# Kernel optimization log

Hardware: AMD Instinct MI355X
Metric: run time of the kernel (lower is better)

Reference implementation:

```python
"""Hybrid bidirectional encoder trunk: DEPTH post-norm DeepNorm layers applied to two request batches that share one set of weights.

Each layer:
  x <- LN(alpha * x + W_out @ concat(A(x), B(x), C(x)))
  x <- LN(alpha * x + SwiGLU(x))
A single combined input projection feeds three parallel head groups:
  A: chunked spatial gating (gMLP SGU), 4 channel groups x 64, full 128x128 position mixing inside each 128-token chunk
  B: differential attention, 4 heads (q/k: 2 x 64 per head, v: 128 per head), ALiBi |t-s| penalty on both softmax maps
  C: 2-D neighbourhood attention on a GRID_W-wide token grid, 4 heads x 64, window min(8,ROWS) x 16, learned 2-D relative bias
Inputs:  x_prompt (BATCH, SEQ, D_MODEL), x_sample (DEC_BATCH, DEC_SEQ, D_MODEL), then the weights
Outputs: (y_prompt (BATCH, SEQ, D_MODEL), y_sample (DEC_BATCH, DEC_SEQ, D_MODEL))
"""
import math
import jax
import jax.numpy as jnp
from jax import lax
import numpy as np

D_MODEL = 1024
BATCH = 8
SEQ = 2048
DEPTH = 2
DEC_BATCH = 16
DEC_SEQ = 4096

HEAD_DIM = 64
A_GROUPS = 4
A_WIDTH = A_GROUPS * HEAD_DIM
CHUNK = 128
B_HEADS = 4
B_WIDTH = B_HEADS * 2 * HEAD_DIM
C_HEADS = 4
C_WIDTH = C_HEADS * HEAD_DIM
MIX_WIDTH = A_WIDTH + B_WIDTH + C_WIDTH
IN_WIDTH = 2 * A_WIDTH + 3 * B_WIDTH + 3 * C_WIDTH
GRID_W = 64
NA_ROWS_MAX = 8
NA_COLS = 16
RPB_ROWS = 2 * NA_ROWS_MAX - 1
RPB_COLS = 2 * NA_COLS - 1
D_FF = ((8 * D_MODEL // 3 + 255) // 256) * 256
DEEPNORM_ALPHA = (2 * DEPTH) ** 0.25
DEEPNORM_BETA = (8 * DEPTH) ** -0.25
LN_EPS = 1e-5
Q_BLOCK = 128


def layer_norm(x, g, b):
    xf = x.astype(jnp.float32)
    mu = jnp.mean(xf, axis=-1, keepdims=True)
    xc = xf - mu
    var = jnp.mean(jnp.square(xc), axis=-1, keepdims=True)
    return (xc * lax.rsqrt(var + LN_EPS) * g + b).astype(x.dtype)


def rms_norm(x, g):
    xf = x.astype(jnp.float32)
    ms = jnp.mean(jnp.square(xf), axis=-1, keepdims=True)
    return (xf * lax.rsqrt(ms + LN_EPS) * g).astype(x.dtype)


def split_projection(h):
    sizes = [A_WIDTH, A_WIDTH, B_WIDTH, B_WIDTH, B_WIDTH, C_WIDTH, C_WIDTH, C_WIDTH]
    idx = np.cumsum(sizes)[:-1].tolist()
    return jnp.split(h, idx, axis=-1)


def spatial_gating(u, v, ln_g, ln_b, w_s, b_s):
    bsz, s, _ = u.shape
    v = layer_norm(v, ln_g, ln_b)
    vc = v.reshape(bsz, s // CHUNK, CHUNK, A_GROUPS, HEAD_DIM)
    mixed = jnp.einsum('gts,bnsgc->bntgc', w_s, vc) + jnp.transpose(b_s)[None, None, :, :, None]
    return u * mixed.reshape(bsz, s, A_WIDTH)


def differential_attention(q, k, v, lam, lam_init, subln_g):
    bsz, s = q.shape[0], q.shape[1]
    nb = s // Q_BLOCK
    scale = HEAD_DIM ** -0.5
    slopes = jnp.exp2(-8.0 * jnp.arange(1, B_HEADS + 1, dtype=jnp.float32) / B_HEADS)
    kpos = jnp.arange(s)
    qb = jnp.transpose((q * scale).reshape(bsz, nb, Q_BLOCK, B_HEADS, 2, HEAD_DIM), (1, 0, 2, 3, 4, 5))

    def block(args):
        qi, i = args
        sc = jnp.einsum('bqhcd,bkhcd->bchqk', qi, k, preferred_element_type=jnp.float32)
        qpos = i * Q_BLOCK + jnp.arange(Q_BLOCK)
        dist = jnp.abs(qpos[:, None] - kpos[None, :]).astype(jnp.float32)
        p = jax.nn.softmax(sc - slopes[:, None, None] * dist, axis=-1)
        attn = p[:, 0] - lam * p[:, 1]
        return jnp.einsum('bhqk,bkhe->bqhe', attn.astype(v.dtype), v)

    out = lax.map(block, (qb, jnp.arange(nb)))
    out = jnp.transpose(out, (1, 0, 2, 3, 4)).reshape(bsz, s, B_HEADS, 2 * HEAD_DIM)
    out = rms_norm(out, subln_g) * (1.0 - lam_init)
    return out.reshape(bsz, s, B_WIDTH)


def neighbourhood_attention(q, k, v, rpb):
    bsz, s = q.shape[0], q.shape[1]
    rows = s // GRID_W
    wr = min(NA_ROWS_MAX, rows)
    wc = NA_COLS
    scale = HEAD_DIM ** -0.5
    qg = jnp.transpose((q * scale).reshape(bsz, rows, GRID_W, C_HEADS, HEAD_DIM), (1, 0, 2, 3, 4))
    kg = k.reshape(bsz, rows, GRID_W, C_HEADS, HEAD_DIM)
    vg = v.reshape(bsz, rows, GRID_W, C_HEADS, HEAD_DIM)
    col = jnp.arange(GRID_W)
    col_start = jnp.clip(col - wc // 2, 0, GRID_W - wc)
    key_cols = col_start[:, None] + jnp.arange(wc)[None, :]
    col_off = key_cols - col[:, None] + (NA_COLS - 1)

    def row_block(args):
        qr, r = args
        r_start = jnp.clip(r - wr // 2, 0, rows - wr)
        kr = lax.dynamic_slice_in_dim(kg, r_start, wr, axis=1)
        vr = lax.dynamic_slice_in_dim(vg, r_start, wr, axis=1)
        kn = kr[:, :, key_cols]
        vn = vr[:, :, key_cols]
        row_off = r_start + jnp.arange(wr) - r + (NA_ROWS_MAX - 1)
        bias = rpb[:, row_off[:, None, None], col_off[None, :, :]]
        sc = jnp.einsum('bqhd,biqjhd->bhqij', qr, kn, preferred_element_type=jnp.float32)
        sc = sc + jnp.transpose(bias, (0, 2, 1, 3)).astype(jnp.float32)[None]
        p = jax.nn.softmax(sc.reshape(bsz, C_HEADS, GRID_W, wr * wc), axis=-1)
        p = p.reshape(bsz, C_HEADS, GRID_W, wr, wc)
        return jnp.einsum('bhqij,biqjhd->bqhd', p.astype(vn.dtype), vn)

    out = lax.map(row_block, (qg, jnp.arange(rows)))
    return jnp.transpose(out, (1, 0, 2, 3, 4)).reshape(bsz, s, C_WIDTH)


def token_mix(x, layer, w_in, w_out, a_ln_g, a_ln_b, a_w_s, a_b_s, lq1, lk1, lq2, lk2, subln_g, rpb):
    bsz, s, _ = x.shape
    h = x @ w_in
    a_u, a_v, b_q, b_k, b_v, c_q, c_k, c_v = split_projection(h)
    out_a = spatial_gating(jax.nn.gelu(a_u), jax.nn.gelu(a_v), a_ln_g, a_ln_b, a_w_s, a_b_s)
    lam_init = 0.8 - 0.6 * math.exp(-0.3 * layer)
    lam = (jnp.exp(jnp.sum(lq1.astype(jnp.float32) * lk1.astype(jnp.float32)))
           - jnp.exp(jnp.sum(lq2.astype(jnp.float32) * lk2.astype(jnp.float32))) + lam_init)
    out_b = differential_attention(
        b_q.reshape(bsz, s, B_HEADS, 2, HEAD_DIM),
        b_k.reshape(bsz, s, B_HEADS, 2, HEAD_DIM),
        b_v.reshape(bsz, s, B_HEADS, 2 * HEAD_DIM),
        lam, lam_init, subln_g)
    out_c = neighbourhood_attention(
        c_q.reshape(bsz, s, C_HEADS, HEAD_DIM),
        c_k.reshape(bsz, s, C_HEADS, HEAD_DIM),
        c_v.reshape(bsz, s, C_HEADS, HEAD_DIM), rpb)
    return jnp.concatenate([out_a, out_b, out_c], axis=-1) @ w_out


def swiglu(x, w_gate, w_up, w_down):
    return (jax.nn.silu(x @ w_gate) * (x @ w_up)) @ w_down


def trunk(x, w_in, w_out, a_ln_g, a_ln_b, a_w_s, a_b_s, b_lambda_q1, b_lambda_k1, b_lambda_q2,
          b_lambda_k2, b_subln_g, c_rpb, w_gate, w_up, w_down, ln_g, ln_b):
    for l in range(DEPTH):
        mix = token_mix(x, l, w_in[l], w_out[l], a_ln_g[l], a_ln_b[l], a_w_s[l], a_b_s[l],
                        b_lambda_q1[l], b_lambda_k1[l], b_lambda_q2[l], b_lambda_k2[l],
                        b_subln_g[l], c_rpb[l])
        x = layer_norm(DEEPNORM_ALPHA * x + mix, ln_g[l, 0], ln_b[l, 0])
        x = layer_norm(DEEPNORM_ALPHA * x + swiglu(x, w_gate[l], w_up[l], w_down[l]), ln_g[l, 1], ln_b[l, 1])
    return x


def setup_inputs(seed: int = 0) -> dict:
    key = jax.random.key(seed)
    ks = jax.random.split(key, 20)
    f32 = jnp.float32

    def nrm(k, shape, scale):
        return jax.random.normal(k, shape, f32) * scale

    x_prompt = nrm(ks[0], (BATCH, SEQ, D_MODEL), 1.0)
    x_sample = nrm(ks[1], (DEC_BATCH, DEC_SEQ, D_MODEL), 1.0)
    col_scale = jnp.concatenate([
        jnp.ones((2 * A_WIDTH + 2 * B_WIDTH,), f32),
        jnp.full((B_WIDTH,), DEEPNORM_BETA, f32),
        jnp.ones((2 * C_WIDTH,), f32),
        jnp.full((C_WIDTH,), DEEPNORM_BETA, f32)])
    w_in = nrm(ks[2], (DEPTH, D_MODEL, IN_WIDTH), D_MODEL ** -0.5) * col_scale
    w_out = nrm(ks[3], (DEPTH, MIX_WIDTH, D_MODEL), MIX_WIDTH ** -0.5 * DEEPNORM_BETA)
    a_ln_g = 1.0 + nrm(ks[4], (DEPTH, A_WIDTH), 0.02)
    a_ln_b = nrm(ks[5], (DEPTH, A_WIDTH), 0.02)
    a_w_s = nrm(ks[6], (DEPTH, A_GROUPS, CHUNK, CHUNK), CHUNK ** -0.5)
    a_b_s = 1.0 + nrm(ks[7], (DEPTH, A_GROUPS, CHUNK), 0.02)
    b_lambda_q1 = nrm(ks[8], (DEPTH, HEAD_DIM), 0.1)
    b_lambda_k1 = nrm(ks[9], (DEPTH, HEAD_DIM), 0.1)
    b_lambda_q2 = nrm(ks[10], (DEPTH, HEAD_DIM), 0.1)
    b_lambda_k2 = nrm(ks[11], (DEPTH, HEAD_DIM), 0.1)
    b_subln_g = 1.0 + nrm(ks[12], (DEPTH, 2 * HEAD_DIM), 0.02)
    c_rpb = nrm(ks[13], (DEPTH, C_HEADS, RPB_ROWS, RPB_COLS), 0.02)
    w_gate = nrm(ks[14], (DEPTH, D_MODEL, D_FF), D_MODEL ** -0.5 * DEEPNORM_BETA)
    w_up = nrm(ks[15], (DEPTH, D_MODEL, D_FF), D_MODEL ** -0.5 * DEEPNORM_BETA)
    w_down = nrm(ks[16], (DEPTH, D_FF, D_MODEL), D_FF ** -0.5 * DEEPNORM_BETA)
    ln_g = 1.0 + nrm(ks[17], (DEPTH, 2, D_MODEL), 0.02)
    ln_b = nrm(ks[18], (DEPTH, 2, D_MODEL), 0.02)
    return {'x_prompt': x_prompt, 'x_sample': x_sample, 'w_in': w_in, 'w_out': w_out,
            'a_ln_g': a_ln_g, 'a_ln_b': a_ln_b, 'a_w_s': a_w_s, 'a_b_s': a_b_s,
            'b_lambda_q1': b_lambda_q1, 'b_lambda_k1': b_lambda_k1,
            'b_lambda_q2': b_lambda_q2, 'b_lambda_k2': b_lambda_k2,
            'b_subln_g': b_subln_g, 'c_rpb': c_rpb,
            'w_gate': w_gate, 'w_up': w_up, 'w_down': w_down,
            'ln_g': ln_g, 'ln_b': ln_b}


def reference(x_prompt, x_sample, w_in, w_out, a_ln_g, a_ln_b, a_w_s, a_b_s, b_lambda_q1, b_lambda_k1,
              b_lambda_q2, b_lambda_k2, b_subln_g, c_rpb, w_gate, w_up, w_down, ln_g, ln_b):
    y_prompt = trunk(x_prompt, w_in, w_out, a_ln_g, a_ln_b, a_w_s, a_b_s, b_lambda_q1, b_lambda_k1,
                     b_lambda_q2, b_lambda_k2, b_subln_g, c_rpb, w_gate, w_up, w_down, ln_g, ln_b)
    y_sample = trunk(x_sample, w_in, w_out, a_ln_g, a_ln_b, a_w_s, a_b_s, b_lambda_q1, b_lambda_k1,
                     b_lambda_q2, b_lambda_k2, b_subln_g, c_rpb, w_gate, w_up, w_down, ln_g, ln_b)
    return (y_prompt, y_sample)
```

## Files before the change

### kernel.hip

```cpp
#include <hip/hip_runtime.h>
#include <hip/hip_cooperative_groups.h>
#include <cstdio>
#include <cstdint>
namespace cg = cooperative_groups;

__device__ __forceinline__ int fresh_tid() { int t = threadIdx.x; asm volatile("" : "+v"(t)); return t; }
namespace pg8 {
#define PG8_LAS __attribute__((address_space(3)))
typedef unsigned short bf16_t;
typedef short bf16x8 __attribute__((ext_vector_type(8)));
typedef float f32x4 __attribute__((ext_vector_type(4)));
typedef unsigned u32x4 __attribute__((ext_vector_type(4)));
constexpr int BM = 256, BK = 64, HALF = 128, HTB = HALF * BK * 2  , STAGE_BYTES = 8 * HTB, NXCD = 8, WGM = 8;

__host__ __device__ __forceinline__ int lds_byte(int r, int c) { const int st = (r >> 4) * 2 + (c >> 5), rr = r & 15, cc = c & 31, ob = rr * 64 + cc * 2; return st * 1024 + (ob ^ (((ob >> 9) & 1) << 5)); }
__host__ __device__ __forceinline__ void stage_rc(int b, int& R, int& C) { const int st = b / 1024, sb = b % 1024, swz = sb ^ (((sb >> 9) & 1) << 5); R = (st >> 1) * 16 + swz / 64; C = (st & 1) * 32 + (swz % 64) / 2; }
__host__ __device__ __forceinline__ int perm32(int rho) { const int n = rho >> 4, i = rho & 15; return 8 * (i >> 2) + 4 * n + (i & 3); }

struct Unit { int pm, pn; };
struct Gemm { const bf16_t* A; const bf16_t* Bt; int M, N, K; };

struct StaticOrder {
    int nM, nN, nwg, G, c;
    __host__ __device__ void init(int M, int N, int G_, int c_) { nM = M / BM; nN = N / BM; nwg = nM * nN; G = G_; c = c_; }
// ... 91 lines not shown
            PG8_WAIT_L(8); PG8_BAR; PG8_WAIT_L(0); PG8_MMA(0, 0, At, B0); PG8_BAR; PG8_SCHED;
            PG8_LDB(B1, 1, 1); PG8_STAGE(PG8_SB(1, 0), b3, voffB);
            PG8_BAR; PG8_WAIT_L(0); PG8_MMA(0, 1, At, B1); PG8_BAR;
            PG8_LDA(At, 1, 1); PG8_STAGE(PG8_SA(1, 0), a3, voffA);
            PG8_BAR; PG8_WAIT_L(0); PG8_MMA(1, 0, At, B0); PG8_BAR; PG8_SCHED;
            PG8_STAGE(PG8_SB(1, 1), b3 + hstep, voffB);
            PG8_WAIT_V(6); PG8_BAR; PG8_MMA(1, 1, At, B1); PG8_BAR;
            }
        }
        if constexpr (ALIGN_EPI) { if (wr == 0) PG8_BAR; }
        if constexpr (!Epi::AFTER_DRAIN) { E(acc, cur, wr, wc, fr, fq); S.done(cur); }
        if (!has_next) break;
#pragma unroll
        for (int a = 0; a < 2; ++a)
#pragma unroll
            for (int b = 0; b < 2; ++b)
#pragma unroll
                for (int m = 0; m < 4; ++m)
#pragma unroll
                    for (int n = 0; n < 2; ++n) acc[a][b][m][n] = (f32x4){0.f, 0.f, 0.f, 0.f};
        cur = nxt; cA = nA; cB = nB; ++ui;
        if constexpr (ALIGN_EPI) { if (wr == 1) PG8_BAR; }
    }
    PG8_WAIT_V(0);
    if constexpr (!ALIGN_EPI) { if (wr == 0) PG8_BAR; }
    PG8_BAR;
    if constexpr (Epi::AFTER_DRAIN) { E.fused(acc, cur, wr, wc, fr, fq, lds, wid, lane); S.done(cur); }
#undef PG8_SA
#undef PG8_SB
#undef PG8_STAGE
#undef PG8_LDA
#undef PG8_LDB
#undef PG8_MMA
#undef PG8_WAIT_V
#undef PG8_WAIT_L
#undef PG8_BAR
#undef PG8_SCHED
}
}

#define LAS __attribute__((address_space(3)))
typedef pg8::bf16_t bf16_t;
typedef pg8::bf16x8 bf16x8;
typedef pg8::f32x4 f32x4;
typedef pg8::u32x4 u32x4;
typedef float f32x16 __attribute__((ext_vector_type(16)));
typedef unsigned u32x2 __attribute__((ext_vector_type(2)));

constexpr int T_TOK = 81920, T_PROMPT = 16384, DM = 1024, INW = 2816, FFW = 2816, NLAYER = 2;
constexpr int S_PROMPT = 2048, S_SAMPLE = 4096;
constexpr float LN_EPS = 1e-5f, ALPHA = 1.4142135623730951f, LOG2E = 1.4426950408889634f;
constexpr float QSCALE = 0.125f * LOG2E;
constexpr size_t MiB = 1u << 20;
constexpr size_t WS_WIN = 0, WS_WOUT = 11 * MiB, WS_WGU = 15 * MiB, WS_WD = 37 * MiB, WS_WSB = 48 * MiB;
constexpr size_t WS_XB = 64 * MiB, WS_MIX = 224 * MiB, WS_H = 384 * MiB, WS_END = 824 * MiB;
constexpr int LDS_BYTES = 147456;

struct Args {
    const float* in[19];
    float* out;
    unsigned char* ws;
};

__device__ __forceinline__ unsigned cvtpk(float lo, float hi) { return pg8::cvt_pk_bf16(lo, hi); }
__device__ __forceinline__ float bf2f(unsigned short h) { return __uint_as_float(((unsigned)h) << 16); }
__device__ __forceinline__ float bflo(unsigned w) { return __uint_as_float(w << 16); }
__device__ __forceinline__ float bfhi(unsigned w) { return __uint_as_float(w & 0xffff0000u); }
__device__ __forceinline__ float fast_exp2(float x) { return __builtin_amdgcn_exp2f(x); }
__device__ __forceinline__ float fast_rcp(float x) { return __builtin_amdgcn_rcpf(x); }
__device__ __forceinline__ float gelu_tanh(float x) {
    const float u = x * (0.7978845608028654f + 0.035677408136300125f * x * x);
    const float e = fast_exp2(-2.0f * LOG2E * u);
    return x * fast_rcp(1.0f + e);
}
__device__ __forceinline__ float silu_f(float x) { return x * fast_rcp(1.0f + fast_exp2(-LOG2E * x)); }
__device__ __forceinline__ float swap_max(float v) {
    auto rr = __builtin_amdgcn_permlane32_swap(__float_as_uint(v), __float_as_uint(v), false, false);
    return fmaxf(__uint_as_float(rr[0]), __uint_as_float(rr[1]));
}
__device__ __forceinline__ float swap_sum(float v) {
    auto rr = __builtin_amdgcn_permlane32_swap(__float_as_uint(v), __float_as_uint(v), false, false);
    return __uint_as_float(rr[0]) + __uint_as_float(rr[1]);
}
__device__ __forceinline__ float wave_sum(float v) {
#pragma unroll
    for (int o = 1; o < 64; o <<= 1) v += __shfl_xor(v, o);
    return v;
}

struct EpiIn {
    static constexpr bool PERM = true, AFTER_DRAIN = false;
    bf16_t* O;
    __device__ __forceinline__ void operator()(const f32x4 (&acc)[2][2][4][2], const pg8::Unit& u, int wr, int wc, int fr, int fq) const {
        const int row0 = u.pm * 256 + wr * 64 + fr, col0 = u.pn * 256 + wc * 32 + 8 * fq;
        const bool dog = u.pn < 2;
        const float sc = (u.pn == 2 || u.pn == 3 || u.pn == 8) ? QSCALE : 1.0f;
#pragma unroll
        for (int ai = 0; ai < 2; ++ai)
#pragma unroll
            for (int m = 0; m < 4; ++m) {
                bf16_t* rowp = O + (size_t)(row0 + ai * 128 + m * 16) * INW + col0;
#pragma unroll
                for (int bj = 0; bj < 2; ++bj) {
                    f32x4 v0 = acc[ai][bj][m][0], v1 = acc[ai][bj][m][1];
                    if (dog) {
#pragma unroll
                        for (int e = 0; e < 4; ++e) { v0[e] = gelu_tanh(v0[e]); v1[e] = gelu_tanh(v1[e]); }
                    }
                    v0 = v0 * sc; v1 = v1 * sc;
                    u32x4 w; w.x = cvtpk(v0[0], v0[1]); w.y = cvtpk(v0[2], v0[3]); w.z = cvtpk(v1[0], v1[1]); w.w = cvtpk(v1[2], v1[3]);
                    *(u32x4*)(rowp + bj * 128) = w;
                }
            }
    }
};
struct EpiGU {
    static constexpr bool PERM = true, AFTER_DRAIN = false;
    bf16_t* O;
    __device__ __forceinline__ void operator()(const f32x4 (&acc)[2][2][4][2], const pg8::Unit& u, int wr, int wc, int fr, int fq) const {
        const int row0 = u.pm * 256 + wr * 64 + fr, col0 = u.pn * 128 + wc * 32 + 8 * fq;
#pragma unroll
        for (int ai = 0; ai < 2; ++ai)
#pragma unroll
            for (int m = 0; m < 4; ++m) {
                bf16_t* rowp = O + (size_t)(row0 + ai * 128 + m * 16) * FFW + col0;
                f32x4 h0, h1;
#pragma unroll
                for (int e = 0; e < 4; ++e) { h0[e] = silu_f(acc[ai][0][m][0][e]) * acc[ai][1][m][0][e]; h1[e] = silu_f(acc[ai][0][m][1][e]) * acc[ai][1][m][1][e]; }
                u32x4 w; w.x = cvtpk(h0[0], h0[1]); w.y = cvtpk(h0[2], h0[3]); w.z = cvtpk(h1[0], h1[1]); w.w = cvtpk(h1[2], h1[3]);
                *(u32x4*)rowp = w;
            }
    }
};
struct EpiRes {
    static constexpr bool PERM = false, AFTER_DRAIN = false;
    float* X;
    __device__ __forceinline__ void operator()(const f32x4 (&acc)[2][2][4][2], const pg8::Unit& u, int wr, int wc, int fr, int fq) const {
        float* base = X + (size_t)(u.pm * 256 + wr * 64 + fr) * DM + u.pn * 256 + wc * 32 + 4 * fq;
#pragma unroll
        for (int ai = 0; ai < 2; ++ai)
#pragma unroll
            for (int m = 0; m < 4; ++m) {
                float* p = base + (size_t)(ai * 128 + m * 16) * DM;
#pragma unroll
                for (int bj = 0; bj < 2; ++bj)
#pragma unroll
                    for (int n = 0; n < 2; ++n) {
                        const f32x4 s = *(const f32x4*)(p + bj * 128 + n * 16);
                        *(f32x4*)(p + bj * 128 + n * 16) = s * ALPHA + acc[ai][bj][m][n];
                    }
                asm volatile("" ::: "memory");
            }
    }
};

__device__ __forceinline__ void transpose_item(const float* W, int K, int N, bf16_t* WT, int mode, LAS float* scr, int item, int lane) {
    const int nblk = N / 32, kb = item / nblk, nb = item % nblk, k0 = 64 * kb, n0 = 32 * nb;
    const int rowbase = (mode == 0) ? n0 : (256 * (n0 / 128) + (n0 % 128) + (mode == 2 ? 128 : 0));
#pragma unroll 8
    for (int i = 0; i < 32; ++i) { const int kk = 2 * i + (lane >> 5); scr[kk * 33 + (lane & 31)] = W[(size_t)(k0 + kk) * N + n0 + (lane & 31)]; }
    asm volatile("s_waitcnt lgkmcnt(0)" ::: "memory");
    const int c = lane & 7;
#pragma unroll
    for (int j = 0; j < 4; ++j) {
        const int n = (lane >> 3) + 8 * j; const LAS float* s = scr + (8 * c) * 33 + n;
        u32x4 o; o.x = cvtpk(s[0 * 33], s[1 * 33]); o.y = cvtpk(s[2 * 33], s[3 * 33]); o.z = cvtpk(s[4 * 33], s[5 * 33]); o.w = cvtpk(s[6 * 33], s[7 * 33]);
        *(u32x4*)(WT + (size_t)(rowbase + n) * K + k0 + 8 * c) = o;
    }
    asm volatile("s_waitcnt lgkmcnt(0)" ::: "memory");
}

__device__ __forceinline__ void prologue(const Args& a, LAS unsigned char* lds) {
    const int tid = fresh_tid(), lane = tid & 63, wave = __builtin_amdgcn_readfirstlane(tid >> 6);
    const int G = gridDim.x, gw = blockIdx.x * 8 + wave, NGW = G * 8;
    LAS float* scr = (LAS float*)(lds + wave * 16384);
    constexpr int I_IN = 16 * 88, I_OUT = 16 * 32, I_G = 16 * 88, I_D = 44 * 32, I_L = I_IN + I_OUT + 2 * I_G + I_D;
    unsigned char* ws = a.ws;
    for (int it = gw; it < NLAYER * I_L; it += NGW) {
        const int l = it / I_L; int r = it % I_L;
        if (r < I_IN) { transpose_item(a.in[2] + (size_t)l * DM * INW, DM, INW, (bf16_t*)(ws + WS_WIN) + (size_t)l * INW * DM, 0, scr, r, lane); continue; } r -= I_IN;
        if (r < I_OUT) { transpose_item(a.in[3] + (size_t)l * DM * DM, DM, DM, (bf16_t*)(ws + WS_WOUT) + (size_t)l * DM * DM, 0, scr, r, lane); continue; } r -= I_OUT;
        if (r < I_G) { transpose_item(a.in[14] + (size_t)l * DM * FFW, DM, FFW, (bf16_t*)(ws + WS_WGU) + (size_t)l * 2 * FFW * DM, 1, scr, r, lane); continue; } r -= I_G;
        if (r < I_G) { transpose_item(a.in[15] + (size_t)l * DM * FFW, DM, FFW, (bf16_t*)(ws + WS_WGU) + (size_t)l * 2 * FFW * DM, 2, scr, r, lane); continue; } r -= I_G;
        transpose_item(a.in[16] + (size_t)l * FFW * DM, FFW, DM, (bf16_t*)(ws + WS_WD) + (size_t)l * DM * FFW, 0, scr, r, lane);
    }
    const int gt = blockIdx.x * 512 + tid, NGT = G * 512;
    for (int i = gt; i < 131072 / 4; i += NGT) {
        const f32x4 v = *(const f32x4*)(a.in[6] + (size_t)i * 4);
        u32x2 o; o.x = cvtpk(v[0], v[1]); o.y = cvtpk(v[2], v[3]);
        *(u32x2*)((bf16_t*)(ws + WS_WSB) + (size_t)i * 4) = o;
    }
    bf16_t* XB = (bf16_t*)(ws + WS_XB);
    for (int i = gt; i < T_TOK * DM / 8; i += NGT) {
        const size_t e = (size_t)i * 8;
        const float* src = (e < (size_t)T_PROMPT * DM) ? (a.in[0] + e) : (a.in[1] + (e - (size_t)T_PROMPT * DM));
        const f32x4 v0 = *(const f32x4*)src, v1 = *(const f32x4*)(src + 4);
        u32x4 o; o.x = cvtpk(v0[0], v0[1]); o.y = cvtpk(v0[2], v0[3]); o.z = cvtpk(v1[0], v1[1]); o.w = cvtpk(v1[2], v1[3]);
        *(u32x4*)(XB + e) = o;
        *(f32x4*)(a.out + e) = v0; *(f32x4*)(a.out + e + 4) = v1;
    }
}

__device__ __forceinline__ void ln_phase(float* X, bf16_t* XB, const float* g, const float* b, bool write_b) {
    const int tid = fresh_tid(), lane = tid & 63, wave = __builtin_amdgcn_readfirstlane(tid >> 6);
    const int gw = blockIdx.x * 8 + wave, NGW = gridDim.x * 8;
    f32x4 gv[4], bv[4];
#pragma unroll
    for (int j = 0; j < 4; ++j) { gv[j] = *(const f32x4*)(g + 4 * lane + 256 * j); bv[j] = *(const f32x4*)(b + 4 * lane + 256 * j); }
    for (int row = gw; row < T_TOK; row += NGW) {
        float* xr = X + (size_t)row * DM + 4 * lane;
        f32x4 v[4]; float s = 0.f;
#pragma unroll
        for (int j = 0; j < 4; ++j) { v[j] = *(const f32x4*)(xr + 256 * j); s += (v[j][0] + v[j][1]) + (v[j][2] + v[j][3]); }
        const float mean = wave_sum(s) * (1.0f / DM); float s2 = 0.f;
#pragma unroll
        for (int j = 0; j < 4; ++j) { v[j] = v[j] - mean; s2 += (v[j][0] * v[j][0] + v[j][1] * v[j][1]) + (v[j][2] * v[j][2] + v[j][3] * v[j][3]); }
        const float rstd = 1.0f / sqrtf(wave_sum(s2) * (1.0f / DM) + LN_EPS);
#pragma unroll
        for (int j = 0; j < 4; ++j) {
            const f32x4 o = v[j] * rstd * gv[j] + bv[j];
            *(f32x4*)(xr + 256 * j) = o;
            if (write_b) { u32x2 w; w.x = cvtpk(o[0], o[1]); w.y = cvtpk(o[2], o[3]); *(u32x2*)(XB + (size_t)row * DM + 4 * lane + 256 * j) = w; }
        }
    }
}

#define MFMA32(a, b, c) __builtin_amdgcn_mfma_f32_32x32x16_bf16((a), (b), (c), 0, 0, 0)
#define MFMA16(a, b, c) __builtin_amdgcn_mfma_f32_16x16x32_bf16((a), (b), (c), 0, 0, 0)

constexpr int SG_P = 272;
__device__ __forceinline__ void sgu_unit(LAS unsigned char* lds, const bf16_t* H, bf16_t* MIX, int chunk, const float* lng, const float* lnb, const bf16_t* wsb, const float* bs) {
    const int tid = fresh_tid(), lane = tid & 63, wave = __builtin_amdgcn_readfirstlane(tid >> 6);
    const int t0 = chunk * 128;
    __syncthreads();
    {
        const int s = tid >> 2, q = tid & 3;
        const bf16_t* src = H + (size_t)(t0 + s) * INW + 256 + 64 * q;
        u32x4 raw[8]; float sum = 0.f;
#pragma unroll
// ... 75 lines not shown
        for (int j = 0; j < 16; ++j) sv[j] = fmaf(coef, (float)((j & 3) + 8 * (j >> 2)), base);
    } else {
#pragma unroll
        for (int j = 0; j < 16; ++j) sv[j] = fmaf(-slope2, fabsf(dql - (float)((j & 3) + 8 * (j >> 2))), negm);
    }
#pragma unroll
    for (int s = 0; s < 4; ++s) {
        const bf16x8 kf = *(const LAS bf16x8*)(kbuf + (32 * kt + l32) * KP + (c * 64 + s * 16 + hi * 8) * 2);
        const bf16x8 qfr = *(const LAS bf16x8*)(qlds + (c * 64 + s * 16) * 2);
        sv = MFMA32(kf, qfr, sv);
        if (s & 1) __builtin_amdgcn_sched_barrier(0);
    }
    float mx = fmaxf(fmaxf(sv[0], sv[1]), sv[2]);
#pragma unroll
    for (int j = 3; j < 15; j += 2) mx = fmaxf(fmaxf(mx, sv[j]), sv[j + 1]);
    mx = fmaxf(mx, sv[15]);
    mx = swap_max(mx);
    if (first || __any(mx > THR)) {
        const float delta = (first || mx > THR) ? mx : 0.0f;
        const float alpha = fast_exp2(-delta);
        negm -= delta; lrun *= alpha;
#pragma unroll
        for (int j = 0; j < 16; ++j) sv[j] -= delta;
#pragma unroll
        for (int et = 0; et < 4; ++et)
#pragma unroll
            for (int j = 0; j < 16; ++j) asm volatile("v_mul_f32 %0, %0, %1" : "+v"(O[et][j]) : "v"(alpha));
    }
    float ps = 0.f;
#pragma unroll
    for (int j = 0; j < 16; ++j) { sv[j] = fast_exp2(sv[j]); ps += sv[j]; }
    lrun += ps;
    bf16x8 pf0, pf1;
    {
        u32x4 w;
        w.x = cvtpk(sv[0], sv[1]); w.y = cvtpk(sv[2], sv[3]); w.z = cvtpk(sv[4], sv[5]); w.w = cvtpk(sv[6], sv[7]); pf0 = __builtin_bit_cast(bf16x8, w);
        w.x = cvtpk(sv[8], sv[9]); w.y = cvtpk(sv[10], sv[11]); w.z = cvtpk(sv[12], sv[13]); w.w = cvtpk(sv[14], sv[15]); pf1 = __builtin_bit_cast(bf16x8, w);
    }
#pragma unroll
    for (int et = 0; et < 4; ++et) {
        const v4i16_t a0 = vtr(vbuf + (32 * kt) * VP + 64 * et), a1 = vtr(vbuf + (32 * kt + 8) * VP + 64 * et);
        const v4i16_t b0 = vtr(vbuf + (32 * kt + 16) * VP + 64 * et), b1 = vtr(vbuf + (32 * kt + 24) * VP + 64 * et);
        const bf16x8 vf0 = (bf16x8){a0[0], a0[1], a0[2], a0[3], a1[0], a1[1], a1[2], a1[3]};
        const bf16x8 vf1 = (bf16x8){b0[0], b0[1], b0[2], b0[3], b1[0], b1[1], b1[2], b1[3]};
        O[et] = MFMA32(vf0, pf0, O[et]);
        O[et] = MFMA32(vf1, pf1, O[et]);
    }
}
__device__ __forceinline__ void dattn_write_k(LAS unsigned char* kbuf, int kkey0, int kpart, const u32x4& r0, const u32x4& r1) {
    *(LAS u32x4*)(kbuf + kkey0 * KP + kpart * 16) = r0;
    *(LAS u32x4*)(kbuf + (kkey0 + 32) * KP + kpart * 16) = r1;
}
__device__ __forceinline__ void dattn_unit(LAS unsigned char* lds, const bf16_t* H, bf16_t* MIX, int tok0, int S, int h, int qb, float lam, float slope2,
                                           const float* subg, float outscale) {
    const int tid = fresh_tid(), lane = tid & 63, wave = __builtin_amdgcn_readfirstlane(tid >> 6), l32 = lane & 31, hi = lane >> 5;
    const int q0 = qb * 256 + wave * 32;
    LAS unsigned char* qlds = lds + ATT_Q_OFF + wave * (32 * KP) + l32 * KP + hi * 16;
    const int kkey0 = tid >> 4, kpart = tid & 15;
    const bf16_t* kg = H + (size_t)(tok0 + kkey0) * INW + 1024 + h * 128 + kpart * 8;
    const bf16_t* vg = kg + 512;
    const int vtr_off = (4 * hi + ((lane & 15) >> 2)) * VP + 32 * ((lane >> 4) & 1) + 8 * (lane & 3);
    const int nt = S / 64;
    __syncthreads();
    {
        const bf16_t* qsrc = H + (size_t)(tok0 + q0) * INW + 512 + h * 128;
#pragma unroll
        for (int i = 0; i < 8; ++i) {
            const int ch = lane + 64 * i, row = ch >> 4, part = ch & 15;
            *(LAS u32x4*)(lds + ATT_Q_OFF + wave * (32 * KP) + row * KP + part * 16) = *(const u32x4*)(qsrc + (size_t)row * INW + part * 8);
        }
    }
    int lo = 4 * qb - 1, hiT = 4 * qb + 4; bool tog = false;
    int tcur = 4 * qb;
    {
        const size_t adv = (size_t)tcur * 64 * INW;
        const u32x4 a0 = *(const u32x4*)(kg + adv), a1 = *(const u32x4*)(kg + adv + (size_t)32 * INW);
        const u32x4 b0 = *(const u32x4*)(vg + adv), b1 = *(const u32x4*)(vg + adv + (size_t)32 * INW);
        dattn_write_k(lds, kkey0, kpart, a0, a1);
        dattn_write_k(lds + ATT_KBUF, kkey0, kpart, b0, b1);
    }
    f32x16 O0[4], O1[4];
#pragma unroll
    for (int et = 0; et < 4; ++et)
#pragma unroll
        for (int j = 0; j < 16; ++j) { O0[et][j] = 0.f; O1[et][j] = 0.f; }
    float negm0 = 0.f, negm1 = 0.f, lrun0 = 0.f, lrun1 = 0.f;
#pragma clang loop unroll(disable)
    for (int step = 0; step < nt; ++step) {
        LAS unsigned char* kb_ = lds + (step & 1) * ATT_BUF;
        LAS unsigned char* vb_ = kb_ + ATT_KBUF;
        LAS unsigned char* kn_ = lds + ((step & 1) ^ 1) * ATT_BUF;
        LAS unsigned char* vn_ = kn_ + ATT_KBUF;
        __syncthreads();
        const int k0 = tcur * 64;
        const bool more = step + 1 < nt;
        size_t adv = 0;
        if (more) {
            int tn;
            if (step + 1 < 4) tn = 4 * qb + step + 1;
            else { const bool takeLo = (lo >= 0) && (hiT >= nt || tog); tog = !tog; if (takeLo) { tn = lo; --lo; } else { tn = hiT; ++hiT; } }
            tcur = tn;
            adv = (size_t)tn * 64 * INW;
        }
        u32x4 r0, r1;
        if (more) { r0 = *(const u32x4*)(kg + adv); r1 = *(const u32x4*)(kg + adv + (size_t)32 * INW); }
        const float dq = (float)(q0 + l32 - k0 - 4 * hi);
        dattn_block(kb_, vb_ + vtr_off, qlds, 0, 0, step == 0, k0, q0, dq, slope2, O0, negm0, lrun0, l32, hi);
        __builtin_amdgcn_sched_barrier(0);
        if (more) { dattn_write_k(kn_, kkey0, kpart, r0, r1); r0 = *(const u32x4*)(vg + adv); r1 = *(const u32x4*)(vg + adv + (size_t)32 * INW); }
        dattn_block(kb_, vb_ + vtr_off, qlds, 0, 1, false, k0 + 32, q0, dq, slope2, O0, negm0, lrun0, l32, hi);
        __builtin_amdgcn_sched_barrier(0);
        dattn_block(kb_, vb_ + vtr_off, qlds, 1, 0, step == 0, k0, q0, dq, slope2, O1, negm1, lrun1, l32, hi);
        __builtin_amdgcn_sched_barrier(0);
        if (more) dattn_write_k(vn_, kkey0, kpart, r0, r1);
        dattn_block(kb_, vb_ + vtr_off, qlds, 1, 1, false, k0 + 32, q0, dq, slope2, O1, negm1, lrun1, l32, hi);
        __builtin_amdgcn_sched_barrier(0);
    }
    const float r0 = fast_rcp(swap_sum(lrun0)), r1 = lam * fast_rcp(swap_sum(lrun1));
    float ss = 0.f;
#pragma unroll
    for (int et = 0; et < 4; ++et)
#pragma unroll
        for (int j = 0; j < 16; ++j) { const float o = O0[et][j] * r0 - O1[et][j] * r1; O0[et][j] = o; ss += o * o; }
    ss = swap_sum(ss);
    const float rms = outscale / sqrtf(ss * (1.0f / 128.0f) + LN_EPS);
    bf16_t* orow = MIX + (size_t)(tok0 + q0 + l32) * DM + 256 + h * 128;
#pragma unroll
    for (int et = 0; et < 4; ++et)
#pragma unroll
        for (int jq = 0; jq < 4; ++jq) {
            const int e = 32 * et + 8 * jq + 4 * hi;
            const f32x4 gq = *(const f32x4*)(subg + e);
            u32x2 w; w.x = cvtpk(O0[et][4 * jq] * rms * gq[0], O0[et][4 * jq + 1] * rms * gq[1]);
            w.y = cvtpk(O0[et][4 * jq + 2] * rms * gq[2], O0[et][4 * jq + 3] * rms * gq[3]);
            *(u32x2*)(orow + e) = w;
        }
}

__device__ __forceinline__ void na_unit(const bf16_t* H, bf16_t* MIX, int tok0, int rows, int r, const float* rpb) {
    const int tid = fresh_tid(), lane = tid & 63, wave = __builtin_amdgcn_readfirstlane(tid >> 6), fr = lane & 15, fq = lane >> 4;
    const int h = wave >> 1;
    const int rs = min(max(r - 4, 0), rows - 8);
    for (int cgi = 0; cgi < 2; ++cgi) {
        const int cgp = 2 * (wave & 1) + cgi;
        const int kc0 = (cgp == 0) ? 0 : (cgp == 1) ? 8 : (cgp == 2) ? 24 : 32;
        const int col = 16 * cgp + fr;
        const int qtok = tok0 + r * 64 + col;
        bf16x8 qf[2];
#pragma unroll
        for (int ks = 0; ks < 2; ++ks) qf[ks] = *(const bf16x8*)(H + (size_t)qtok * INW + 2048 + h * 64 + ks * 32 + fq * 8);
        f32x4 sc[8][2];
#pragma unroll
        for (int i = 0; i < 8; ++i)
#pragma unroll
            for (int t = 0; t < 2; ++t) {
                const int ktok = tok0 + (rs + i) * 64 + kc0 + 16 * t + fr;
                const bf16_t* kp = H + (size_t)ktok * INW + 2304 + h * 64 + fq * 8;
                const bf16x8 k0 = *(const bf16x8*)kp, k1 = *(const bf16x8*)(kp + 32);
                f32x4 a = (f32x4){0.f, 0.f, 0.f, 0.f};
                a = MFMA16(k0, qf[0], a); a = MFMA16(k1, qf[1], a);
                sc[i][t] = a;
            }
        const int cs = min(max(col - 8, 0), 48);
        float mx = -1e30f;
#pragma unroll
        for (int i = 0; i < 8; ++i) {
            const int row_off = rs + i - r + 7;
#pragma unroll
            for (int t = 0; t < 2; ++t)
#pragma unroll
                for (int ii = 0; ii < 4; ++ii) {
                    const int kc = kc0 + 16 * t + 4 * fq + ii;
                    const bool valid = (kc >= cs) && (kc < cs + 16);
                    const int col_off = valid ? (kc - col + 15) : 0;
                    const float bias = rpb[(h * 15 + row_off) * 31 + col_off] * LOG2E;
                    const float v = valid ? (sc[i][t][ii] + bias) : -1e30f;
                    sc[i][t][ii] = v; mx = fmaxf(mx, v);
                }
        }
        mx = fmaxf(mx, __shfl_xor(mx, 16)); mx = fmaxf(mx, __shfl_xor(mx, 32));
        float sum = 0.f;
#pragma unroll
        for (int i = 0; i < 8; ++i)
#pragma unroll
            for (int t = 0; t < 2; ++t)
#pragma unroll
                for (int ii = 0; ii < 4; ++ii) { const float p = fast_exp2(sc[i][t][ii] - mx); sc[i][t][ii] = p; sum += p; }
        sum += __shfl_xor(sum, 16); sum += __shfl_xor(sum, 32);
        const float rinv = fast_rcp(sum);
        f32x4 o[4];
#pragma unroll
        for (int et = 0; et < 4; ++et) o[et] = (f32x4){0.f, 0.f, 0.f, 0.f};
#pragma unroll
        for (int i = 0; i < 8; ++i) {
            u32x4 w; w.x = cvtpk(sc[i][0][0], sc[i][0][1]); w.y = cvtpk(sc[i][0][2], sc[i][0][3]); w.z = cvtpk(sc[i][1][0], sc[i][1][1]); w.w = cvtpk(sc[i][1][2], sc[i][1][3]);
            const bf16x8 pf = __builtin_bit_cast(bf16x8, w);
            const bf16_t* vbase = H + (size_t)(tok0 + (rs + i) * 64 + kc0 + 4 * fq) * INW + 2560 + h * 64 + fr;
#pragma unroll
            for (int et = 0; et < 4; ++et) {
                bf16x8 vf;
#pragma unroll
                for (int ii = 0; ii < 4; ++ii) {
                    vf[ii] = (short)vbase[(size_t)ii * INW + 16 * et];
                    vf[4 + ii] = (short)vbase[(size_t)(16 + ii) * INW + 16 * et];
                }
                o[et] = MFMA16(vf, pf, o[et]);
            }
        }
        bf16_t* orow = MIX + (size_t)qtok * DM + 768 + h * 64 + 4 * fq;
#pragma unroll
        for (int et = 0; et < 4; ++et) {
            u32x2 w; w.x = cvtpk(o[et][0] * rinv, o[et][1] * rinv); w.y = cvtpk(o[et][2] * rinv, o[et][3] * rinv);
            *(u32x2*)(orow + 16 * et) = w;
        }
    }
}

__global__ void __launch_bounds__(512, 2) fwd_megakernel(Args a) {
    extern __shared__ __attribute__((aligned(16))) unsigned char lds_raw[];
    LAS unsigned char* lds = (LAS unsigned char*)lds_raw;
    cg::grid_group grid = cg::this_grid();
    const int G = gridDim.x, bx = blockIdx.x;
    unsigned char* ws = a.ws;
    bf16_t* XB = (bf16_t*)(ws + WS_XB); bf16_t* MIX = (bf16_t*)(ws + WS_MIX); bf16_t* Hb = (bf16_t*)(ws + WS_H);
    float* OUT = a.out;

    prologue(a, lds);
    grid.sync();

    for (int l = 0; l < NLAYER; ++l) {
        {
            pg8::Gemm g{XB, (const bf16_t*)(ws + WS_WIN) + (size_t)l * INW * DM, T_TOK, INW, DM};
            pg8::StaticOrder S; S.init(T_TOK, INW, G, bx);
            EpiIn E{Hb};
            pg8::gemm_phase<EpiIn, pg8::StaticOrder, true, true>(lds, g, S, E);
        }
        grid.sync();
        {
            const int lane = fresh_tid() & 63;
            const float lam_init = (l == 0) ? 0.2f : (0.8f - 0.6f * 0.7408182206817179f);
            const float s1 = wave_sum(a.in[8][l * 64 + lane] * a.in[9][l * 64 + lane]);
            const float s2 = wave_sum(a.in[10][l * 64 + lane] * a.in[11][l * 64 + lane]);
            const float lam = __uint_as_float(__builtin_amdgcn_readfirstlane(__float_as_uint(expf(s1) - expf(s2) + lam_init)));
            const float* subg = a.in[12] + l * 128;
            const int x = bx & 7, m = bx >> 3;
            for (int u = bx; u < 1280; u += G) {
                int tok0, S, h, qb;
                if (u < 1024) { const int j = u >> 8, uu = u & 255, xx = uu & 7, mm = uu >> 3; const int bh = j * 16 + xx * 2 + (mm >> 4); qb = mm & 15; S = S_SAMPLE; tok0 = T_PROMPT + (bh >> 2) * S_SAMPLE; h = bh & 3; }
                else { const int uu = u - 1024, xx = uu & 7, mm = uu >> 3; const int bh = xx * 4 + (mm >> 3); qb = mm & 7; S = S_PROMPT; tok0 = (bh >> 2) * S_PROMPT; h = bh & 3; }
                const float slope2 = LOG2E * ((h == 0) ? 0.25f : (h == 1) ? 0.0625f : (h == 2) ? 0.015625f : 0.00390625f);
                dattn_unit(lds, Hb, MIX, tok0, S, h, qb, lam, slope2, subg, 1.0f - lam_init);
            }
            for (int c = bx; c < T_TOK / 128; c += G)
                sgu_unit(lds, Hb, MIX, c, a.in[4] + l * 256, a.in[5] + l * 256, (const bf16_t*)(ws + WS_WSB) + (size_t)l * 4 * 128 * 128, a.in[7] + l * 512);
            const int nrows = T_TOK / 64;
            for (int k = bx; k < nrows; k += G) {
                int R = k;
                if (G == 256) R = x * 160 + m * 5 + (k >> 8);
                int tok0, rows, r;
                if (R < 256) { tok0 = (R >> 5) * S_PROMPT; rows = 32; r = R & 31; }
                else { const int Rp = R - 256; tok0 = T_PROMPT + (Rp >> 6) * S_SAMPLE; rows = 64; r = Rp & 63; }
                na_unit(Hb, MIX, tok0, rows, r, a.in[13] + l * 4 * 15 * 31);
            }
        }
        grid.sync();
        {
            pg8::Gemm g{MIX, (const bf16_t*)(ws + WS_WOUT) + (size_t)l * DM * DM, T_TOK, DM, DM};
            pg8::StaticOrder S; S.init(T_TOK, DM, G, bx);
            EpiRes E{OUT};
            pg8::gemm_phase<EpiRes, pg8::StaticOrder, true, true>(lds, g, S, E);
        }
        grid.sync();
        ln_phase(OUT, XB, a.in[17] + (l * 2 + 0) * DM, a.in[18] + (l * 2 + 0) * DM, true);
        grid.sync();
        {
            pg8::Gemm g{XB, (const bf16_t*)(ws + WS_WGU) + (size_t)l * 2 * FFW * DM, T_TOK, 2 * FFW, DM};
            pg8::StaticOrder S; S.init(T_TOK, 2 * FFW, G, bx);
            EpiGU E{Hb};
            pg8::gemm_phase<EpiGU, pg8::StaticOrder, true, true>(lds, g, S, E);
        }
        grid.sync();
        {
            pg8::Gemm g{Hb, (const bf16_t*)(ws + WS_WD) + (size_t)l * DM * FFW, T_TOK, DM, FFW};
            pg8::StaticOrder S; S.init(T_TOK, DM, G, bx);
            EpiRes E{OUT};
            pg8::gemm_phase<EpiRes, pg8::StaticOrder, true, true>(lds, g, S, E);
        }
        grid.sync();
        ln_phase(OUT, XB, a.in[17] + (l * 2 + 1) * DM, a.in[18] + (l * 2 + 1) * DM, l + 1 < NLAYER);
        if (l + 1 < NLAYER) grid.sync();
    }
}

extern "C" void kernel_launch(void* const* d_in, const int* in_sizes, int n_in, void* d_out, int out_size, void* d_ws, size_t ws_size, hipStream_t stream) {
    static int grid_blocks = 0;
    if (grid_blocks == 0) {
        if (n_in != 19 || ws_size < WS_END) { fprintf(stderr, "kernel_launch: unexpected n_in %d / ws_size %zu\n", n_in, ws_size); grid_blocks = -1; return; }
        int dev = 0, cus = 0, per_cu = 0;
        hipGetDevice(&dev);
        hipDeviceGetAttribute(&cus, hipDeviceAttributeMultiprocessorCount, dev);
        if (hipFuncSetAttribute((const void*)fwd_megakernel, hipFuncAttributeMaxDynamicSharedMemorySize, LDS_BYTES) != hipSuccess) fprintf(stderr, "kernel_launch: hipFuncSetAttribute failed\n");
        if (hipOccupancyMaxActiveBlocksPerMultiprocessor(&per_cu, (const void*)fwd_megakernel, 512, LDS_BYTES) != hipSuccess || per_cu < 1) { fprintf(stderr, "kernel_launch: occupancy query says %d\n", per_cu); per_cu = 1; }
        (void)hipGetLastError();
        grid_blocks = cus * per_cu;
    }
    if (grid_blocks < 0) return;
    Args a{};
    for (int i = 0; i < 19; ++i) a.in[i] = (const float*)d_in[i];
    a.out = (float*)d_out; a.ws = (unsigned char*)d_ws;
    void* args[] = {&a};
    hipError_t e = hipLaunchCooperativeKernel((const void*)fwd_megakernel, dim3(grid_blocks), dim3(512), args, LDS_BYTES, stream);
    if (e != hipSuccess) fprintf(stderr, "cooperative launch failed: %s (grid %d)\n", hipGetErrorString(e), grid_blocks);
}
```

Before: 8.176 ms.

## Bound ALiBi attention key range from runtime q/k norm stats; stage NA values in LDS

The input-projection epilogue now records per-sequence, per-head maximum squared norms of the q/k columns through atomicMax into a workspace buffer. The differential attention uses these to bound the dot-product magnitude and computes a distance beyond which the ALiBi penalty makes probabilities negligible, then skips those key tiles. Neighbourhood attention is also restructured so each block handles two rows for one head, with V tiles and the scaled relative bias staged in LDS and read through transposed LDS loads. It also remaps unit ordering. The skipping is an approximation that depends on the bound and threshold being conservative, and it adds atomics and reductions to the GEMM epilogue.

```diff
diff --git a/kernel.hip b/kernel.hip
--- a/kernel.hip
+++ b/kernel.hip
@@ -167,7 +167,8 @@
 constexpr float LN_EPS = 1e-5f, ALPHA = 1.4142135623730951f, LOG2E = 1.4426950408889634f;
 constexpr float QSCALE = 0.125f * LOG2E;
 constexpr size_t MiB = 1u << 20;
-constexpr size_t WS_WIN = 0, WS_WOUT = 11 * MiB, WS_WGU = 15 * MiB, WS_WD = 37 * MiB, WS_WSB = 48 * MiB;
+constexpr size_t WS_WIN = 0, WS_WOUT = 11 * MiB, WS_WGU = 15 * MiB, WS_WD = 37 * MiB, WS_WSB = 48 * MiB, WS_STAT = 49 * MiB;
+constexpr int NSEQ = 24, STAT_L = NSEQ * 32;
 constexpr size_t WS_XB = 64 * MiB, WS_MIX = 224 * MiB, WS_H = 384 * MiB, WS_END = 824 * MiB;
 constexpr int LDS_BYTES = 147456;
 
@@ -205,11 +206,13 @@
 
 struct EpiIn {
     static constexpr bool PERM = true, AFTER_DRAIN = false;
-    bf16_t* O;
+    bf16_t* O; unsigned* stat;
     __device__ __forceinline__ void operator()(const f32x4 (&acc)[2][2][4][2], const pg8::Unit& u, int wr, int wc, int fr, int fq) const {
         const int row0 = u.pm * 256 + wr * 64 + fr, col0 = u.pn * 256 + wc * 32 + 8 * fq;
         const bool dog = u.pn < 2;
         const float sc = (u.pn == 2 || u.pn == 3 || u.pn == 8) ? QSCALE : 1.0f;
+        const bool dostat = (u.pn >= 2 && u.pn <= 5);
+        float best0 = 0.f, best1 = 0.f;
 #pragma unroll
         for (int ai = 0; ai < 2; ++ai)
 #pragma unroll
@@ -225,8 +228,22 @@
                     v0 = v0 * sc; v1 = v1 * sc;
                     u32x4 w; w.x = cvtpk(v0[0], v0[1]); w.y = cvtpk(v0[2], v0[3]); w.z = cvtpk(v1[0], v1[1]); w.w = cvtpk(v1[2], v1[3]);
                     *(u32x4*)(rowp + bj * 128) = w;
+                    if (dostat) {
+                        float ss = (v0[0] * v0[0] + v0[1] * v0[1]) + (v0[2] * v0[2] + v0[3] * v0[3]) + (v1[0] * v1[0] + v1[1] * v1[1]) + (v1[2] * v1[2] + v1[3] * v1[3]);
+                        ss += __shfl_xor(ss, 16); ss += __shfl_xor(ss, 32);
+                        if (bj == 0) best0 = fmaxf(best0, ss); else best1 = fmaxf(best1, ss);
+                    }
                 }
             }
+        if (dostat) {
+#pragma unroll
+            for (int o = 1; o < 16; o <<= 1) { best0 = fmaxf(best0, __shfl_xor(best0, o)); best1 = fmaxf(best1, __shfl_xor(best1, o)); }
+            if ((threadIdx.x & 63) == 0) {
+                const int seq = (u.pm < 64) ? (u.pm >> 3) : (8 + ((u.pm - 64) >> 4));
+                unsigned* sp = stat + seq * 32 + (u.pn - 2) * 8 + wc;
+                atomicMax(sp, __float_as_uint(best0)); atomicMax(sp + 4, __float_as_uint(best1));
+            }
+        }
     }
 };
 struct EpiGU {
@@ -300,6 +317,7 @@
         transpose_item(a.in[16] + (size_t)l * FFW * DM, FFW, DM, (bf16_t*)(ws + WS_WD) + (size_t)l * DM * FFW, 0, scr, r, lane);
     }
     const int gt = blockIdx.x * 512 + tid, NGT = G * 512;
+    for (int i = gt; i < NLAYER * STAT_L; i += NGT) ((unsigned*)(ws + WS_STAT))[i] = 0u;
     for (int i = gt; i < 131072 / 4; i += NGT) {
         const f32x4 v = *(const f32x4*)(a.in[6] + (size_t)i * 4);
         u32x2 o; o.x = cvtpk(v[0], v[1]); o.y = cvtpk(v[2], v[3]);
@@ -481,7 +499,7 @@
     *(LAS u32x4*)(kbuf + (kkey0 + 32) * KP + kpart * 16) = r1;
 }
 __device__ __forceinline__ void dattn_unit(LAS unsigned char* lds, const bf16_t* H, bf16_t* MIX, int tok0, int S, int h, int qb, float lam, float slope2,
-                                           const float* subg, float outscale) {
+                                           const float* subg, float outscale, int dthr) {
     const int tid = fresh_tid(), lane = tid & 63, wave = __builtin_amdgcn_readfirstlane(tid >> 6), l32 = lane & 31, hi = lane >> 5;
     const int q0 = qb * 256 + wave * 32;
     LAS unsigned char* qlds = lds + ATT_Q_OFF + wave * (32 * KP) + l32 * KP + hi * 16;
@@ -489,7 +507,9 @@
     const bf16_t* kg = H + (size_t)(tok0 + kkey0) * INW + 1024 + h * 128 + kpart * 8;
     const bf16_t* vg = kg + 512;
     const int vtr_off = (4 * hi + ((lane & 15) >> 2)) * VP + 32 * ((lane >> 4) & 1) + 8 * (lane & 3);
-    const int nt = S / 64;
+    const int tmin = (256 * qb - 63 - dthr <= 0) ? 0 : ((256 * qb - 63 - dthr + 63) >> 6);
+    const int tmax = min(S / 64 - 1, (256 * qb + 255 + dthr) >> 6);
+    const int nt = tmax - tmin + 1;
     __syncthreads();
     {
         const bf16_t* qsrc = H + (size_t)(tok0 + q0) * INW + 512 + h * 128;
@@ -527,7 +547,7 @@
         if (more) {
             int tn;
             if (step + 1 < 4) tn = 4 * qb + step + 1;
-            else { const bool takeLo = (lo >= 0) && (hiT >= nt || tog); tog = !tog; if (takeLo) { tn = lo; --lo; } else { tn = hiT; ++hiT; } }
+            else { const bool takeLo = (lo >= tmin) && (hiT > tmax || tog); tog = !tog; if (takeLo) { tn = lo; --lo; } else { tn = hiT; ++hiT; } }
             tcur = tn;
             adv = (size_t)tn * 64 * INW;
         }
@@ -566,82 +586,88 @@
         }
 }
 
-__device__ __forceinline__ void na_unit(const bf16_t* H, bf16_t* MIX, int tok0, int rows, int r, const float* rpb) {
+constexpr int NA_VP = 144, NA_RPB_OFF = 576 * NA_VP;
+__device__ __forceinline__ void na_unit(LAS unsigned char* lds, const bf16_t* H, bf16_t* MIX, int tok0, int rows, int r0, int h, const float* rpb) {
     const int tid = fresh_tid(), lane = tid & 63, wave = __builtin_amdgcn_readfirstlane(tid >> 6), fr = lane & 15, fq = lane >> 4;
-    const int h = wave >> 1;
-    const int rs = min(max(r - 4, 0), rows - 8);
-    for (int cgi = 0; cgi < 2; ++cgi) {
-        const int cgp = 2 * (wave & 1) + cgi;
-        const int kc0 = (cgp == 0) ? 0 : (cgp == 1) ? 8 : (cgp == 2) ? 24 : 32;
-        const int col = 16 * cgp + fr;
-        const int qtok = tok0 + r * 64 + col;
-        bf16x8 qf[2];
-#pragma unroll
-        for (int ks = 0; ks < 2; ++ks) qf[ks] = *(const bf16x8*)(H + (size_t)qtok * INW + 2048 + h * 64 + ks * 32 + fq * 8);
-        f32x4 sc[8][2];
-#pragma unroll
-        for (int i = 0; i < 8; ++i)
-#pragma unroll
-            for (int t = 0; t < 2; ++t) {
-                const int ktok = tok0 + (rs + i) * 64 + kc0 + 16 * t + fr;
-                const bf16_t* kp = H + (size_t)ktok * INW + 2304 + h * 64 + fq * 8;
-                const bf16x8 k0 = *(const bf16x8*)kp, k1 = *(const bf16x8*)(kp + 32);
-                f32x4 a = (f32x4){0.f, 0.f, 0.f, 0.f};
-                a = MFMA16(k0, qf[0], a); a = MFMA16(k1, qf[1], a);
-                sc[i][t] = a;
-            }
-        const int cs = min(max(col - 8, 0), 48);
-        float mx = -1e30f;
-#pragma unroll
-        for (int i = 0; i < 8; ++i) {
-            const int row_off = rs + i - r + 7;
-#pragma unroll
-            for (int t = 0; t < 2; ++t)
-#pragma unroll
-                for (int ii = 0; ii < 4; ++ii) {
-                    const int kc = kc0 + 16 * t + 4 * fq + ii;
-                    const bool valid = (kc >= cs) && (kc < cs + 16);
-                    const int col_off = valid ? (kc - col + 15) : 0;
-                    const float bias = rpb[(h * 15 + row_off) * 31 + col_off] * LOG2E;
-                    const float v = valid ? (sc[i][t][ii] + bias) : -1e30f;
-                    sc[i][t][ii] = v; mx = fmaxf(mx, v);
-                }
-        }
-        mx = fmaxf(mx, __shfl_xor(mx, 16)); mx = fmaxf(mx, __shfl_xor(mx, 32));
-        float sum = 0.f;
-#pragma unroll
-        for (int i = 0; i < 8; ++i)
-#pragma unroll
-            for (int t = 0; t < 2; ++t)
-#pragma unroll
-                for (int ii = 0; ii < 4; ++ii) { const float p = fast_exp2(sc[i][t][ii] - mx); sc[i][t][ii] = p; sum += p; }
-        sum += __shfl_xor(sum, 16); sum += __shfl_xor(sum, 32);
-        const float rinv = fast_rcp(sum);
-        f32x4 o[4];
-#pragma unroll
-        for (int et = 0; et < 4; ++et) o[et] = (f32x4){0.f, 0.f, 0.f, 0.f};
-#pragma unroll
-        for (int i = 0; i < 8; ++i) {
-            u32x4 w; w.x = cvtpk(sc[i][0][0], sc[i][0][1]); w.y = cvtpk(sc[i][0][2], sc[i][0][3]); w.z = cvtpk(sc[i][1][0], sc[i][1][1]); w.w = cvtpk(sc[i][1][2], sc[i][1][3]);
-            const bf16x8 pf = __builtin_bit_cast(bf16x8, w);
-            const bf16_t* vbase = H + (size_t)(tok0 + (rs + i) * 64 + kc0 + 4 * fq) * INW + 2560 + h * 64 + fr;
-#pragma unroll
-            for (int et = 0; et < 4; ++et) {
-                bf16x8 vf;
-#pragma unroll
-                for (int ii = 0; ii < 4; ++ii) {
-                    vf[ii] = (short)vbase[(size_t)ii * INW + 16 * et];
-                    vf[4 + ii] = (short)vbase[(size_t)(16 + ii) * INW + 16 * et];
-                }
-                o[et] = MFMA16(vf, pf, o[et]);
-            }
-        }
-        bf16_t* orow = MIX + (size_t)qtok * DM + 768 + h * 64 + 4 * fq;
+    const int rsA = min(max(r0 - 4, 0), rows - 8), rsB = min(max(r0 - 3, 0), rows - 8);
+    const int nkeys = (rsB - rsA + 8) * 64;
+    LAS float* rpbl = (LAS float*)(lds + NA_RPB_OFF);
+    __syncthreads();
+    {
+        const bf16_t* vsrc = H + (size_t)(tok0 + rsA * 64) * INW + 2560 + h * 64;
+        for (int c = tid; c < nkeys * 8; c += 512) {
+            const int key = c >> 3, part = c & 7;
+            *(LAS u32x4*)(lds + key * NA_VP + part * 16) = *(const u32x4*)(vsrc + (size_t)key * INW + part * 8);
+        }
+        for (int i = tid; i < 465; i += 512) rpbl[i] = rpb[h * 465 + i] * LOG2E;
+    }
+    __syncthreads();
+    const int rsel = wave >> 2, cgp = wave & 3;
+    const int r = r0 + rsel, rs = rsel ? rsB : rsA;
+    const int kc0 = (cgp == 0) ? 0 : (cgp == 1) ? 8 : (cgp == 2) ? 24 : 32;
+    const int col = 16 * cgp + fr;
+    const int qtok = tok0 + r * 64 + col;
+    bf16x8 qf[2];
+#pragma unroll
+    for (int ks = 0; ks < 2; ++ks) qf[ks] = *(const bf16x8*)(H + (size_t)qtok * INW + 2048 + h * 64 + ks * 32 + fq * 8);
+    f32x4 sc[8][2];
+    const bf16_t* kbase = H + (size_t)(tok0 + rs * 64 + kc0 + fr) * INW + 2304 + h * 64 + fq * 8;
+#pragma unroll
+    for (int i = 0; i < 8; ++i)
+#pragma unroll
+        for (int t = 0; t < 2; ++t) {
+            const bf16_t* kp = kbase + (size_t)(i * 64 + 16 * t) * INW;
+            const bf16x8 k0 = *(const bf16x8*)kp, k1 = *(const bf16x8*)(kp + 32);
+            f32x4 a = (f32x4){0.f, 0.f, 0.f, 0.f};
+            a = MFMA16(k0, qf[0], a); a = MFMA16(k1, qf[1], a);
+            sc[i][t] = a;
+        }
+    const int cs = min(max(col - 8, 0), 48);
+    float mx = -1e30f;
+#pragma unroll
+    for (int i = 0; i < 8; ++i) {
+        const int row_off = rs + i - r + 7;
+#pragma unroll
+        for (int t = 0; t < 2; ++t)
+#pragma unroll
+            for (int ii = 0; ii < 4; ++ii) {
+                const int kc = kc0 + 16 * t + 4 * fq + ii;
+                const bool valid = (kc >= cs) && (kc < cs + 16);
+                const int col_off = valid ? (kc - col + 15) : 0;
+                const float v = valid ? (sc[i][t][ii] + rpbl[row_off * 31 + col_off]) : -1e30f;
+                sc[i][t][ii] = v; mx = fmaxf(mx, v);
+            }
+    }
+    mx = fmaxf(mx, __shfl_xor(mx, 16)); mx = fmaxf(mx, __shfl_xor(mx, 32));
+    float sum = 0.f;
+#pragma unroll
+    for (int i = 0; i < 8; ++i)
+#pragma unroll
+        for (int t = 0; t < 2; ++t)
+#pragma unroll
+            for (int ii = 0; ii < 4; ++ii) { const float p = fast_exp2(sc[i][t][ii] - mx); sc[i][t][ii] = p; sum += p; }
+    sum += __shfl_xor(sum, 16); sum += __shfl_xor(sum, 32);
+    const float rinv = fast_rcp(sum);
+    f32x4 o[4];
+#pragma unroll
+    for (int et = 0; et < 4; ++et) o[et] = (f32x4){0.f, 0.f, 0.f, 0.f};
+    const LAS unsigned char* vtrp = lds + ((rs - rsA) * 64 + kc0 + 4 * fq + (fr >> 2)) * NA_VP + (fr & 3) * 8;
+#pragma unroll
+    for (int i = 0; i < 8; ++i) {
+        u32x4 w; w.x = cvtpk(sc[i][0][0], sc[i][0][1]); w.y = cvtpk(sc[i][0][2], sc[i][0][3]); w.z = cvtpk(sc[i][1][0], sc[i][1][1]); w.w = cvtpk(sc[i][1][2], sc[i][1][3]);
+        const bf16x8 pf = __builtin_bit_cast(bf16x8, w);
 #pragma unroll
         for (int et = 0; et < 4; ++et) {
-            u32x2 w; w.x = cvtpk(o[et][0] * rinv, o[et][1] * rinv); w.y = cvtpk(o[et][2] * rinv, o[et][3] * rinv);
-            *(u32x2*)(orow + 16 * et) = w;
-        }
+            const v4i16_t a0 = vtr(vtrp + (i * 64) * NA_VP + 32 * et), a1 = vtr(vtrp + (i * 64 + 16) * NA_VP + 32 * et);
+            const bf16x8 vf = (bf16x8){a0[0], a0[1], a0[2], a0[3], a1[0], a1[1], a1[2], a1[3]};
+            o[et] = MFMA16(vf, pf, o[et]);
+        }
+    }
+    bf16_t* orow = MIX + (size_t)qtok * DM + 768 + h * 64 + 4 * fq;
+#pragma unroll
+    for (int et = 0; et < 4; ++et) {
+        u32x2 w; w.x = cvtpk(o[et][0] * rinv, o[et][1] * rinv); w.y = cvtpk(o[et][2] * rinv, o[et][3] * rinv);
+        *(u32x2*)(orow + 16 * et) = w;
     }
 }
 
@@ -661,7 +687,7 @@
         {
             pg8::Gemm g{XB, (const bf16_t*)(ws + WS_WIN) + (size_t)l * INW * DM, T_TOK, INW, DM};
             pg8::StaticOrder S; S.init(T_TOK, INW, G, bx);
-            EpiIn E{Hb};
+            EpiIn E{Hb, (unsigned*)(ws + WS_STAT) + l * STAT_L};
             pg8::gemm_phase<EpiIn, pg8::StaticOrder, true, true>(lds, g, S, E);
         }
         grid.sync();
@@ -672,24 +698,29 @@
             const float s2 = wave_sum(a.in[10][l * 64 + lane] * a.in[11][l * 64 + lane]);
             const float lam = __uint_as_float(__builtin_amdgcn_readfirstlane(__float_as_uint(expf(s1) - expf(s2) + lam_init)));
             const float* subg = a.in[12] + l * 128;
-            const int x = bx & 7, m = bx >> 3;
+            const float* stat = (const float*)(ws + WS_STAT) + l * STAT_L;
             for (int u = bx; u < 1280; u += G) {
-                int tok0, S, h, qb;
-                if (u < 1024) { const int j = u >> 8, uu = u & 255, xx = uu & 7, mm = uu >> 3; const int bh = j * 16 + xx * 2 + (mm >> 4); qb = mm & 15; S = S_SAMPLE; tok0 = T_PROMPT + (bh >> 2) * S_SAMPLE; h = bh & 3; }
-                else { const int uu = u - 1024, xx = uu & 7, mm = uu >> 3; const int bh = xx * 4 + (mm >> 3); qb = mm & 7; S = S_PROMPT; tok0 = (bh >> 2) * S_PROMPT; h = bh & 3; }
+                int tok0, S, h, qb, seq;
+                if (u < 1024) {
+                    const int j = u >> 8, uu = u & 255, xx = uu & 7, mm = uu >> 3; const int t = xx * 2 + (mm >> 4);
+                    seq = 8 + 4 * j + (t >> 2); h = ((t & 3) + j) & 3; qb = ((mm & 15) + 5 * j) & 15; S = S_SAMPLE; tok0 = T_PROMPT + (seq - 8) * S_SAMPLE;
+                } else { const int uu = u - 1024, xx = uu & 7, mm = uu >> 3; const int bh = xx * 4 + (mm >> 3); qb = mm & 7; S = S_PROMPT; seq = bh >> 2; tok0 = seq * S_PROMPT; h = bh & 3; }
                 const float slope2 = LOG2E * ((h == 0) ? 0.25f : (h == 1) ? 0.0625f : (h == 2) ? 0.015625f : 0.00390625f);
-                dattn_unit(lds, Hb, MIX, tok0, S, h, qb, lam, slope2, subg, 1.0f - lam_init);
+                const float* sq = stat + seq * 32 + 4 * h; const float* sk = sq + 16;
+                const float b0 = sqrtf((sq[0] + sq[1]) * (sk[0] + sk[1])), b1 = sqrtf((sq[2] + sq[3]) * (sk[2] + sk[3]));
+                const float Bn = 1.02f * fmaxf(b0, b1) + 0.01f;
+                const float dth = fminf((2.0f * Bn + 36.0f) / slope2 + 1.0f, 1.0e6f);
+                const int dthr = __builtin_amdgcn_readfirstlane((int)dth);
+                dattn_unit(lds, Hb, MIX, tok0, S, h, qb, lam, slope2, subg, 1.0f - lam_init, dthr);
             }
             for (int c = bx; c < T_TOK / 128; c += G)
                 sgu_unit(lds, Hb, MIX, c, a.in[4] + l * 256, a.in[5] + l * 256, (const bf16_t*)(ws + WS_WSB) + (size_t)l * 4 * 128 * 128, a.in[7] + l * 512);
-            const int nrows = T_TOK / 64;
-            for (int k = bx; k < nrows; k += G) {
-                int R = k;
-                if (G == 256) R = x * 160 + m * 5 + (k >> 8);
-                int tok0, rows, r;
-                if (R < 256) { tok0 = (R >> 5) * S_PROMPT; rows = 32; r = R & 31; }
-                else { const int Rp = R - 256; tok0 = T_PROMPT + (Rp >> 6) * S_SAMPLE; rows = 64; r = Rp & 63; }
-                na_unit(Hb, MIX, tok0, rows, r, a.in[13] + l * 4 * 15 * 31);
+            for (int U = bx; U < (T_TOK / 128) * 4; U += G) {
+                const int rp = U >> 2, hh = U & 3;
+                int tok0, rows, r0;
+                if (rp < 128) { tok0 = (rp >> 4) * S_PROMPT; rows = 32; r0 = (rp & 15) * 2; }
+                else { const int q = rp - 128; tok0 = T_PROMPT + (q >> 5) * S_SAMPLE; rows = 64; r0 = (q & 31) * 2; }
+                na_unit(lds, Hb, MIX, tok0, rows, r0, hh, a.in[13] + l * 4 * 15 * 31);
             }
         }
         grid.sync();
```

New measurement: 7.280 ms. 11.0% less time.
